# Kernel optimization log

Measured on AMD Instinct MI355X. Metric: run time of the kernel, lower is better.

The kernel has to match this reference:

```python
import math
import jax, jax.numpy as jnp
from jax import lax
import numpy as np

D_MODEL = 2048
BATCH = 8
SEQ = 2048
DEPTH = 4
DEC_BATCH = 4
DEC_SEQ = 8192

N_MIXERS = 3
N_RG_LAYERS = (DEPTH + 2) // 3
N_SSD_LAYERS = (DEPTH + 1) // 3
N_NA_LAYERS = DEPTH // 3
ALPHA = (2 * DEPTH) ** 0.25
BETA = (8 * DEPTH) ** -0.25
LN_EPS = 1e-5
CONV_W = 4
CONV_PAD_L = 1
LRU_W = D_MODEL
LRU_BLOCKS = 8
LRU_BW = LRU_W // LRU_BLOCKS
LRU_C = 8.0
SSD_D_INNER = 2 * D_MODEL
SSD_HEAD_DIM = 64
SSD_HEADS = SSD_D_INNER // SSD_HEAD_DIM
SSD_GROUPS = 8
SSD_STATE = 128
SSD_CHUNK = 128
SSD_CONV_DIM = SSD_D_INNER + 2 * SSD_GROUPS * SSD_STATE
SSD_IN_DIM = SSD_D_INNER + SSD_CONV_DIM + 2 * SSD_HEADS
GRID_W = 64
WIN_H = 8
WIN_W = 16
NA_HEAD_DIM = 128
NA_HEADS = D_MODEL // NA_HEAD_DIM
NA_QBLK = WIN_W
NA_KBLK = 2 * WIN_W
NA_NBLK = GRID_W // NA_QBLK
MLP_HIDDEN = 4 * D_MODEL


def layer_norm(x, g, b):
    xf = x.astype(jnp.float32)
    mu = jnp.mean(xf, axis=-1, keepdims=True)
    xc = xf - mu
    var = jnp.mean(xc * xc, axis=-1, keepdims=True)
    return (xc * lax.rsqrt(var + LN_EPS) * g + b).astype(x.dtype)


def centred_dwconv(x, w, b):
    L = x.shape[1]
    xp = jnp.pad(x, ((0, 0), (CONV_PAD_L, CONV_W - 1 - CONV_PAD_L), (0, 0)))
    y = b
    for k in range(CONV_W):
        y = y + xp[:, k:k + L] * w[k]
    return y


def _lin_combine(left, right):
    a1, b1 = left
    a2, b2 = right
    return a1 * a2, a2 * b1 + b2


def linear_scan(a, b, reverse):
    if reverse:
        a, b = jnp.flip(a, axis=1), jnp.flip(b, axis=1)
    _, h = lax.associative_scan(_lin_combine, (a, b), axis=1)
    return jnp.flip(h, axis=1) if reverse else h


def rglru_mixer(x, w_in, conv_w, conv_b, w_a, b_a, w_x, b_x, lam, w_out):
    bsz, L, _ = x.shape
    gate, u = jnp.split(x @ w_in, 2, axis=-1)
    gate = jax.nn.gelu(gate)
    u = centred_dwconv(u, conv_w, conv_b)
    ub = u.reshape(bsz, L, LRU_BLOCKS, LRU_BW)
    h = jnp.zeros((bsz, L, LRU_W), jnp.float32)
    for d in range(2):
        r = jax.nn.sigmoid(jnp.einsum('blnk,nkj->blnj', ub, w_a[d]).reshape(bsz, L, LRU_W) + b_a[d])
        i = jax.nn.sigmoid(jnp.einsum('blnk,nkj->blnj', ub, w_x[d]).reshape(bsz, L, LRU_W) + b_x[d])
        log_a = -LRU_C * r.astype(jnp.float32) * jax.nn.softplus(-lam[d].astype(jnp.float32))
        a = jnp.exp(log_a)
        inp = jnp.sqrt(-jnp.expm1(2.0 * log_a)) * (i * u).astype(jnp.float32)
        h = h + linear_scan(a, inp, reverse=(d == 1))
    y = (h * gate.astype(jnp.float32)).astype(x.dtype)
    return y @ w_out


def ssd_chunked(xs, dt, A, B, C):
    bsz, L, H, P = xs.shape
    G, N = B.shape[-2:]
    Hg = H // G
    nc = L // SSD_CHUNK
    f32 = jnp.float32
    x = xs.astype(f32).reshape(bsz, nc, SSD_CHUNK, G, Hg, P)
    dt = dt.astype(f32).reshape(bsz, nc, SSD_CHUNK, G, Hg)
    B = B.astype(f32).reshape(bsz, nc, SSD_CHUNK, G, N)
    C = C.astype(f32).reshape(bsz, nc, SSD_CHUNK, G, N)
    xdt = x * dt[..., None]
    a_cum = jnp.cumsum(dt * A.astype(f32).reshape(G, Hg), axis=2)
    causal = jnp.tril(jnp.ones((SSD_CHUNK, SSD_CHUNK), dtype=bool))
    seg = a_cum[:, :, :, None] - a_cum[:, :, None, :]
    decay = jnp.exp(jnp.where(causal[:, :, None, None], seg, -jnp.inf))
    cb = jnp.einsum('bclgn,bcsgn->bclsg', C, B)
    y_diag = jnp.einsum('bclsgh,bcsghp->bclghp', cb[..., None] * decay, xdt)
    decay_end = jnp.exp(a_cum[:, :, -1:] - a_cum)
    states = jnp.einsum('bclgn,bclghp->bcghpn', B, xdt * decay_end[..., None])
    chunk_decay = jnp.exp(a_cum[:, :, -1])

    def carry_step(h, inp):
        st, dec = inp
        return h * dec[..., None, None] + st, h

    h0 = jnp.zeros((bsz, G, Hg, P, N), f32)
    _, h_in = lax.scan(carry_step, h0, (jnp.moveaxis(states, 1, 0), jnp.moveaxis(chunk_decay, 1, 0)))
    h_in = jnp.moveaxis(h_in, 0, 1)
    y_off = jnp.einsum('bclgn,bcghpn->bclghp', C, h_in) * jnp.exp(a_cum)[..., None]
    return (y_diag + y_off).reshape(bsz, L, H, P)


def ssd_mixer(x, w_in, conv_w, conv_b, dt_bias, a_log, d_skip, norm_g, w_out):
    bsz, L, _ = x.shape
    f32 = jnp.float32
    proj = x @ w_in
    z, xbc, dt = jnp.split(proj, [SSD_D_INNER, SSD_D_INNER + SSD_CONV_DIM], axis=-1)
    xbc = jax.nn.silu(centred_dwconv(xbc, conv_w, conv_b))
    xs, Bm, Cm = jnp.split(xbc, [SSD_D_INNER, SSD_D_INNER + SSD_GROUPS * SSD_STATE], axis=-1)
    xs = xs.reshape(bsz, L, SSD_HEADS, SSD_HEAD_DIM)
    Bm = Bm.reshape(bsz, L, SSD_GROUPS, SSD_STATE)
    Cm = Cm.reshape(bsz, L, SSD_GROUPS, SSD_STATE)
    dt = jax.nn.softplus(dt.astype(f32).reshape(bsz, L, 2, SSD_HEADS) + dt_bias.astype(f32))
    A = -jnp.exp(a_log.astype(f32))
    flip = lambda t: jnp.flip(t, axis=1)
    y_f = ssd_chunked(xs, dt[:, :, 0], A[0], Bm, Cm)
    y_b = flip(ssd_chunked(flip(xs), flip(dt[:, :, 1]), A[1], flip(Bm), flip(Cm)))
    y = y_f + y_b + xs.astype(f32) * d_skip.astype(f32)[:, None]
    y = y.reshape(bsz, L, SSD_D_INNER) * jax.nn.silu(z.astype(f32))
    yg = y.reshape(bsz, L, SSD_GROUPS, SSD_D_INNER // SSD_GROUPS)
    yg = yg * lax.rsqrt(jnp.mean(yg * yg, axis=-1, keepdims=True) + LN_EPS)
    y = (yg.reshape(bsz, L, SSD_D_INNER) * norm_g).astype(x.dtype)
    return y @ w_out


def natten_mixer(x, w_qkv, b_qkv, rpb, w_out):
    bsz, L, _ = x.shape
    rows = L // GRID_W
    kh = min(WIN_H, rows)
    qkv = (x @ w_qkv + b_qkv).reshape(bsz, rows, GRID_W, 3, NA_HEADS, NA_HEAD_DIM)
    q = qkv[:, :, :, 0] * (NA_HEAD_DIM ** -0.5)
    k = qkv[:, :, :, 1]
    v = qkv[:, :, :, 2]
    qcol = np.arange(GRID_W).reshape(NA_NBLK, NA_QBLK)
    kstart = np.clip(np.arange(NA_NBLK) * NA_QBLK - WIN_W // 2, 0, GRID_W - NA_KBLK)
    kcol = kstart[:, None] + np.arange(NA_KBLK)
    wstart = np.clip(qcol - WIN_W // 2, 0, GRID_W - WIN_W)
    col_ok = (kcol[:, None, :] >= wstart[..., None]) & (kcol[:, None, :] < wstart[..., None] + WIN_W)
    dx_idx = np.clip(kcol[:, None, :] - qcol[:, :, None] + WIN_W - 1, 0, 2 * WIN_W - 2)
    col_bias = jnp.transpose(rpb[:, :, dx_idx], (0, 2, 3, 1, 4)).astype(jnp.float32)
    kc = k[:, :, kcol]
    vc = v[:, :, kcol]
    q = q.reshape(bsz, rows, NA_NBLK, NA_QBLK, NA_HEADS, NA_HEAD_DIM)

    def row_block(r):
        rs = jnp.clip(r - kh // 2, 0, rows - kh)
        kr = lax.dynamic_slice_in_dim(kc, rs, kh, axis=1)
        vr = lax.dynamic_slice_in_dim(vc, rs, kh, axis=1)
        qr = lax.dynamic_index_in_dim(q, r, axis=1, keepdims=False)
        s = jnp.einsum('bjqhd,bkjchd->bhjqkc', qr, kr).astype(jnp.float32)
        dy_idx = rs + jnp.arange(kh) - r + (WIN_H - 1)
        s = s + jnp.take(col_bias, dy_idx, axis=3)[None]
        s = jnp.where(col_ok[:, :, None, :], s, -jnp.inf)
        p = jax.nn.softmax(s.reshape(bsz, NA_HEADS, NA_NBLK, NA_QBLK, kh * NA_KBLK), axis=-1)
        p = p.reshape(s.shape).astype(vr.dtype)
        return jnp.einsum('bhjqkc,bkjchd->bjqhd', p, vr)

    o = lax.map(row_block, jnp.arange(rows))
    o = jnp.moveaxis(o, 0, 1).reshape(bsz, L, D_MODEL)
    return o @ w_out


def sq_relu_mlp(x, w_up, w_down):
    return jnp.square(jax.nn.relu(x @ w_up)) @ w_down


def setup_inputs(seed: int = 0) -> dict:
    key = jax.random.key(seed)
    ks = iter(jax.random.split(key, 32))
    f32 = jnp.float32

    def nrm(shape, fan_in, scale=1.0):
        return jax.random.normal(next(ks), shape, f32) * (scale * fan_in ** -0.5)

    def small(shape, s=0.01):
        return jax.random.normal(next(ks), shape, f32) * s

    x_prompt = jax.random.normal(next(ks), (BATCH, SEQ, D_MODEL), f32)
    x_sample = jax.random.normal(next(ks), (DEC_BATCH, DEC_SEQ, D_MODEL), f32)
    nR, nS, nN = N_RG_LAYERS, N_SSD_LAYERS, N_NA_LAYERS
    rg_w_in = nrm((nR, D_MODEL, 2 * LRU_W), D_MODEL)
    rg_conv_w = nrm((nR, CONV_W, LRU_W), CONV_W)
    rg_conv_b = small((nR, LRU_W))
    rg_w_a = nrm((nR, 2, LRU_BLOCKS, LRU_BW, LRU_BW), LRU_BW)
    rg_b_a = small((nR, 2, LRU_W))
    rg_w_x = nrm((nR, 2, LRU_BLOCKS, LRU_BW, LRU_BW), LRU_BW)
    rg_b_x = small((nR, 2, LRU_W))
    a0 = jax.random.uniform(next(ks), (nR, 2, LRU_W), f32, minval=0.9, maxval=0.999)
    s0 = a0 ** (1.0 / LRU_C)
    rg_lambda = jnp.log(s0) - jnp.log1p(-s0)
    rg_w_out = nrm((nR, LRU_W, D_MODEL), LRU_W, BETA)
    ssd_w_in = nrm((nS, D_MODEL, SSD_IN_DIM), D_MODEL)
    ssd_conv_w = nrm((nS, CONV_W, SSD_CONV_DIM), CONV_W)
    ssd_conv_b = small((nS, SSD_CONV_DIM))
    dt0 = jnp.exp(jax.random.uniform(next(ks), (nS, 2, SSD_HEADS), f32, minval=math.log(1e-3), maxval=math.log(1e-1)))
    ssd_dt_bias = dt0 + jnp.log(-jnp.expm1(-dt0))
    ssd_a_log = jnp.log(jax.random.uniform(next(ks), (nS, 2, SSD_HEADS), f32, minval=1.0, maxval=16.0))
    ssd_d = 1.0 + small((nS, SSD_HEADS))
    ssd_norm_g = 1.0 + small((nS, SSD_D_INNER))
    ssd_w_out = nrm((nS, SSD_D_INNER, D_MODEL), SSD_D_INNER, BETA)
    na_w_qkv = nrm((nN, D_MODEL, 3 * D_MODEL), D_MODEL)
    na_b_qkv = small((nN, 3 * D_MODEL))
    na_rpb = small((nN, NA_HEADS, 2 * WIN_H - 1, 2 * WIN_W - 1), 0.02)
    na_w_out = nrm((nN, D_MODEL, D_MODEL), D_MODEL, BETA)
    mlp_w_up = nrm((DEPTH, D_MODEL, MLP_HIDDEN), D_MODEL)
    mlp_w_down = nrm((DEPTH, MLP_HIDDEN, D_MODEL), MLP_HIDDEN, BETA)
    ln1_g = 1.0 + small((DEPTH, D_MODEL))
    ln1_b = small((DEPTH, D_MODEL))
    ln2_g = 1.0 + small((DEPTH, D_MODEL))
    ln2_b = small((DEPTH, D_MODEL))
    return {"x_prompt": x_prompt, "x_sample": x_sample,
            "rg_w_in": rg_w_in, "rg_conv_w": rg_conv_w, "rg_conv_b": rg_conv_b,
            "rg_w_a": rg_w_a, "rg_b_a": rg_b_a, "rg_w_x": rg_w_x, "rg_b_x": rg_b_x,
            "rg_lambda": rg_lambda, "rg_w_out": rg_w_out,
            "ssd_w_in": ssd_w_in, "ssd_conv_w": ssd_conv_w, "ssd_conv_b": ssd_conv_b,
            "ssd_dt_bias": ssd_dt_bias, "ssd_a_log": ssd_a_log, "ssd_d": ssd_d,
            "ssd_norm_g": ssd_norm_g, "ssd_w_out": ssd_w_out,
            "na_w_qkv": na_w_qkv, "na_b_qkv": na_b_qkv, "na_rpb": na_rpb, "na_w_out": na_w_out,
            "mlp_w_up": mlp_w_up, "mlp_w_down": mlp_w_down,
            "ln1_g": ln1_g, "ln1_b": ln1_b, "ln2_g": ln2_g, "ln2_b": ln2_b}


# ... rest of the reference not shown
```

## Files before the change

### kernel.hip

```cpp
#include <hip/hip_runtime.h>
#include <cstdio>
#include <cstdint>

#ifndef MK_N_LAUNCHES
#define MK_N_LAUNCHES 1
#endif
#ifndef MK_CHECK
#define MK_CHECK 0
#endif

#define LAS __attribute__((address_space(3)))
#define GAS __attribute__((address_space(1)))
typedef unsigned short bf16;
typedef short bf16x8 __attribute__((ext_vector_type(8)));
typedef short s16x4 __attribute__((ext_vector_type(4)));
typedef float f32x2 __attribute__((ext_vector_type(2)));
typedef float f32x4 __attribute__((ext_vector_type(4)));
typedef float f32x16 __attribute__((ext_vector_type(16)));
typedef unsigned u32x2 __attribute__((ext_vector_type(2)));
typedef unsigned u32x4 __attribute__((ext_vector_type(4)));
typedef __bf16 bf16x2_t __attribute__((ext_vector_type(2)));
typedef short v4i16_t __attribute__((ext_vector_type(4)));
typedef GAS unsigned gu32;

// ... 591 lines not shown
        unsigned outw[16][4];
#pragma unroll
        for (int i = 0; i < 16; ++i) {
            float y[8];
#pragma unroll
            for (int j = 0; j < 8; ++j) y[j] = bias[j];
#pragma unroll
            for (int k = 0; k < 4; ++k) { const u32x4 r = rows[i + k];
                y[0] += w[k][0] * bflo(r.x); y[1] += w[k][1] * bfhi(r.x); y[2] += w[k][2] * bflo(r.y); y[3] += w[k][3] * bfhi(r.y);
                y[4] += w[k][4] * bflo(r.z); y[5] += w[k][5] * bfhi(r.z); y[6] += w[k][6] * bflo(r.w); y[7] += w[k][7] * bfhi(r.w); }
            if (MODE == 1) {
#pragma unroll
                for (int j = 0; j < 8; ++j) y[j] = siluf_(y[j]); }
            outw[i][0] = pk2(y[0], y[1]); outw[i][1] = pk2(y[2], y[3]); outw[i][2] = pk2(y[4], y[5]); outw[i][3] = pk2(y[6], y[7]);
        }
        if (MODE == 0 || c0 >= 4096) {
            bf16* ob; int ldo, cc;
            if (MODE == 0) { ob = out0; ldo = C; cc = c0; } else if (c0 < 5120) { ob = out1; ldo = 1024; cc = c0 - 4096; } else { ob = out2; ldo = 1024; cc = c0 - 5120; }
#pragma unroll
            for (int i = 0; i < 16; ++i) *(u32x4*)(ob + (size_t)(t0 + i) * ldo + cc) = (u32x4){outw[i][0], outw[i][1], outw[i][2], outw[i][3]};
        } else {
            const int chunk = t0 >> 7, s0 = t0 & 127, head = c0 >> 6, p0 = c0 & 63;
            bf16* xb = out0 + ((size_t)(chunk * 64 + head) * 64 + p0) * 128 + s0;
#pragma unroll
            for (int j = 0; j < 8; ++j) {
                unsigned e[8];
#pragma unroll
                for (int q = 0; q < 8; ++q) { const unsigned a = outw[2 * q][j >> 1], b = outw[2 * q + 1][j >> 1];
                    e[q] = (j & 1) ? ((a >> 16) | (b & 0xffff0000u)) : ((a & 0xffffu) | (b << 16)); }
                *(u32x4*)(xb + (size_t)j * 128) = (u32x4){e[0], e[1], e[2], e[3]}; *(u32x4*)(xb + (size_t)j * 128 + 8) = (u32x4){e[4], e[5], e[6], e[7]};
            }
        }
    }
}

__device__ __forceinline__ void p_rg_scan_a(const Frame& F0, const bf16* LA, const bf16* INP, float* HEND, float* PROD) {
    const Frame F = phase_frame(F0);
    for (int it = F.gw; it < 128 * 2 * 4; it += F.ngw) {
        const int cb = it & 3, d = (it >> 2) & 1, ck = it >> 3, c0 = cb * 512 + F.lane * 8;
        const bf16* la = LA + (size_t)d * TG * D + (size_t)ck * 64 * D + c0; const bf16* ip = INP + (size_t)d * TG * D + (size_t)ck * 64 * D + c0;
        float h[8], ls[8];
#pragma unroll
        for (int j = 0; j < 8; ++j) { h[j] = 0.f; ls[j] = 0.f; }
#pragma unroll 8
        for (int i = 0; i < 64; ++i) { const int t = d ? 63 - i : i;
            const u32x4 lw = *(const u32x4*)(la + (size_t)t * D), iw = *(const u32x4*)(ip + (size_t)t * D);
            const float l[8] = {bflo(lw.x), bfhi(lw.x), bflo(lw.y), bfhi(lw.y), bflo(lw.z), bfhi(lw.z), bflo(lw.w), bfhi(lw.w)};
            const float x[8] = {bflo(iw.x), bfhi(iw.x), bflo(iw.y), bfhi(iw.y), bflo(iw.z), bfhi(iw.z), bflo(iw.w), bfhi(iw.w)};
#pragma unroll
            for (int j = 0; j < 8; ++j) { h[j] = __expf(l[j]) * h[j] + x[j]; ls[j] += l[j]; } }
        float* he = HEND + ((size_t)ck * 2 + d) * D + c0; float* pr = PROD + ((size_t)ck * 2 + d) * D + c0;
        *(f32x4*)he = (f32x4){h[0], h[1], h[2], h[3]}; *(f32x4*)(he + 4) = (f32x4){h[4], h[5], h[6], h[7]};
        *(f32x4*)pr = (f32x4){__expf(ls[0]), __expf(ls[1]), __expf(ls[2]), __expf(ls[3])}; *(f32x4*)(pr + 4) = (f32x4){__expf(ls[4]), __expf(ls[5]), __expf(ls[6]), __expf(ls[7])};
    }
}
__device__ __forceinline__ void p_rg_scan_b(const Frame& F0, const float* __restrict__ HEND, const float* __restrict__ PROD, float* __restrict__ HIN, int L) {
    const Frame F = phase_frame(F0);
    const int nck = L / 64, nseq = TG / L, total = nseq * 2 * D;
    for (int e = F.gw * 64 + F.lane; e < total; e += F.ngw * 64) {
        const int c = e % D, d = (e / D) & 1, sq = e / (2 * D);
        float h = 0.f;
        for (int k0 = 0; k0 < nck; k0 += 16) {
            float p[16], he[16];
#pragma unroll
            for (int j = 0; j < 16; ++j) { const int k = k0 + j, ck = sq * nck + (d ? nck - 1 - k : k); const size_t o = ((size_t)ck * 2 + d) * D + c; p[j] = PROD[o]; he[j] = HEND[o]; }
#pragma unroll
            for (int j = 0; j < 16; ++j) { const int k = k0 + j, ck = sq * nck + (d ? nck - 1 - k : k); const size_t o = ((size_t)ck * 2 + d) * D + c; HIN[o] = h; h = p[j] * h + he[j]; }
        }
    }
}
__device__ __forceinline__ void p_rg_scan_c(const Frame& F0, const bf16* LA, const bf16* INP, const float* HIN, const bf16* GATE, bf16* Y) {
    const Frame F = phase_frame(F0);
    for (int it = F.gw; it < 128 * 16; it += F.ngw) {
        const int cb = it & 15, ck = it >> 4, c0 = cb * 128 + F.lane * 2;
        const size_t base = (size_t)ck * 64 * D + c0;
        const unsigned* la0 = (const unsigned*)(LA + base); const unsigned* ip0 = (const unsigned*)(INP + base);
        const unsigned* la1 = (const unsigned*)(LA + (size_t)TG * D + base); const unsigned* ip1 = (const unsigned*)(INP + (size_t)TG * D + base);
        const unsigned* gt = (const unsigned*)(GATE + base); unsigned* yo = (unsigned*)(Y + base);
        f32x2 hf[64];
        { const f32x2 hi = *(const f32x2*)(HIN + ((size_t)ck * 2 + 0) * D + c0); float h0 = hi.x, h1 = hi.y;
#pragma unroll
          for (int t = 0; t < 64; ++t) { const unsigned lw = la0[(size_t)t * (D / 2)], iw = ip0[(size_t)t * (D / 2)];
              h0 = __expf(bflo(lw)) * h0 + bflo(iw); h1 = __expf(bfhi(lw)) * h1 + bfhi(iw); hf[t] = (f32x2){h0, h1}; } }
        { const f32x2 hi = *(const f32x2*)(HIN + ((size_t)ck * 2 + 1) * D + c0); float h0 = hi.x, h1 = hi.y;
#pragma unroll
          for (int i = 0; i < 64; ++i) { const int t = 63 - i; const unsigned lw = la1[(size_t)t * (D / 2)], iw = ip1[(size_t)t * (D / 2)], gw = gt[(size_t)t * (D / 2)];
              h0 = __expf(bflo(lw)) * h0 + bflo(iw); h1 = __expf(bfhi(lw)) * h1 + bfhi(iw);
              yo[(size_t)t * (D / 2)] = pk2((hf[t].x + h0) * bflo(gw), (hf[t].y + h1) * bfhi(gw)); } }
    }
}

constexpr int PB = 272;
__device__ __forceinline__ s16x4 tr_read(const LAS unsigned char* p) { return __builtin_bit_cast(s16x4, __builtin_amdgcn_ds_read_tr16_b64_v4i16((LAS v4i16_t*)p)); }
__device__ __forceinline__ bf16x8 cat8(s16x4 lo, s16x4 hi) { return __builtin_shufflevector(lo, hi, 0, 1, 2, 3, 4, 5, 6, 7); }
__device__ __forceinline__ bf16x8 scale8(bf16x8 v, const float* w) {
    const u32x4 u = __builtin_bit_cast(u32x4, v); u32x4 o;
    o.x = pk2(bflo(u.x) * w[0], bfhi(u.x) * w[1]); o.y = pk2(bflo(u.y) * w[2], bfhi(u.y) * w[3]); o.z = pk2(bflo(u.z) * w[4], bfhi(u.z) * w[5]); o.w = pk2(bflo(u.w) * w[6], bfhi(u.w) * w[7]);
    return __builtin_bit_cast(bf16x8, o);
}
__device__ __forceinline__ bf16x8 scale8s(bf16x8 v, float w) {
    const u32x4 u = __builtin_bit_cast(u32x4, v); u32x4 o;
    o.x = pk2(bflo(u.x) * w, bfhi(u.x) * w); o.y = pk2(bflo(u.y) * w, bfhi(u.y) * w); o.z = pk2(bflo(u.z) * w, bfhi(u.z) * w); o.w = pk2(bflo(u.w) * w, bfhi(u.w) * w);
    return __builtin_bit_cast(bf16x8, o);
}
__device__ __forceinline__ void stage_img(const Frame& F, const bf16* src, int ld, LAS unsigned char* img) {
#pragma unroll
    for (int i = 0; i < 4; ++i) { const int idx = F.tid + 512 * i, r = idx >> 4, ch = idx & 15; *(LAS u32x4*)(img + r * PB + ch * 16) = *(const u32x4*)(src + (size_t)r * ld + ch * 8); }
}
__device__ __forceinline__ void ssd_tables(const Frame& F, const float* DT, int t0, int head, float A0, float A1, LAS float* tab) {
    const int L = F.lane; const float* dp = DT + (size_t)(t0 + 2 * L) * 128 + head;
    const float a0 = dp[0], a1 = dp[128], b0 = dp[64], b1 = dp[128 + 64];
    float sa = a0 + a1, sb = b0 + b1, ia = sa, ib = sb;
#pragma unroll
    for (int o = 1; o < 64; o <<= 1) { const float xa = shfl_lane(ia, (L - o) & 63), xb = shfl_lane(ib, (L - o) & 63); if (L >= o) { ia += xa; ib += xb; } }
    const float totb = shfl_lane(ib, 63);
    const float ea = ia - sa, eb = ib - sb;
    tab[2 * L] = A0 * (ea + a0); tab[2 * L + 1] = A0 * (ea + a0 + a1);
    tab[128 + 2 * L] = A1 * (totb - eb); tab[128 + 2 * L + 1] = A1 * (totb - eb - b0);
    tab[256 + 2 * L] = a0; tab[256 + 2 * L + 1] = a1; tab[384 + 2 * L] = b0; tab[384 + 2 * L + 1] = b1;
}
__device__ __forceinline__ void p_ssd_states(const Frame& F0, const bf16* XT, const bf16* BMt, const float* DT, const float* alog, bf16* ST, float* DEC) {
    const Frame F = phase_frame(F0);
    LAS unsigned char* img = F.lds; LAS float* tab = (LAS float*)(F.lds + 36864 + F.wave * 2048);
    const int L = F.lane, h = L >> 5, l31 = L & 31, q = (L & 15) >> 2, p4 = L & 3, blk = (L >> 4) & 1;
    for (int it = blockIdx.x; it < 64 * 8; it += F.G) {
        const int c = it >> 3, g = it & 7, head = g * 8 + F.wave, t0 = c * 128;
        stage_img(F, BMt + (size_t)t0 * 1024 + g * 128, 1024, img);
        const float A0 = -__expf(alog[head]), A1 = -__expf(alog[64 + head]);
        ssd_tables(F, DT, t0, head, A0, A1, tab);
        __syncthreads();
        const float afe = tab[127], ab0 = tab[128];
        if (L == 0) { DEC[(c * 2 + 0) * 64 + head] = __expf(afe); DEC[(c * 2 + 1) * 64 + head] = __expf(ab0); }
        const bf16* xt = XT + (size_t)(c * 64 + head) * 64 * 128;
#pragma unroll 1
        for (int dir = 0; dir < 2; ++dir) {
            f32x16 acc[4][2];
#pragma unroll
            for (int a = 0; a < 4; ++a)
#pragma unroll
                for (int b = 0; b < 2; ++b)
#pragma unroll
                    for (int r = 0; r < 16; ++r) acc[a][b][r] = 0.f;
            const float eref = dir ? ab0 : afe;
#pragma unroll 2
            for (int ks = 0; ks < 8; ++ks) {
                const int s0 = 16 * ks + 8 * h;
                float w[8];
#pragma unroll
                for (int j = 0; j < 8; ++j) w[j] = __expf(eref - tab[dir * 128 + s0 + j]) * tab[256 + dir * 128 + s0 + j];
                bf16x8 bfr[2];
#pragma unroll
                for (int pt = 0; pt < 2; ++pt) bfr[pt] = scale8(*(const bf16x8*)(xt + (size_t)(32 * pt + l31) * 128 + s0), w);
#pragma unroll
                for (int nt = 0; nt < 4; ++nt) {
                    const LAS unsigned char* ad = img + (16 * ks + 8 * h + q) * PB + (32 * nt + 16 * blk + 4 * p4) * 2;
                    const bf16x8 afr = cat8(tr_read(ad), tr_read(ad + 4 * PB));
#pragma unroll
                    for (int pt = 0; pt < 2; ++pt) acc[nt][pt] = __builtin_amdgcn_mfma_f32_32x32x16_bf16(afr, bfr[pt], acc[nt][pt], 0, 0, 0);
                }
            }
            bf16* st = ST + ((size_t)(c * 2 + dir) * 64 + head) * 8192;
#pragma unroll
            for (int nt = 0; nt < 4; ++nt)
#pragma unroll
                for (int pt = 0; pt < 2; ++pt)
#pragma unroll
                    for (int qd = 0; qd < 4; ++qd) { u32x2 w2; w2.x = pk2(acc[nt][pt][4 * qd], acc[nt][pt][4 * qd + 1]); w2.y = pk2(acc[nt][pt][4 * qd + 2], acc[nt][pt][4 * qd + 3]);
                        *(u32x2*)(st + (size_t)(32 * pt + l31) * 128 + 32 * nt + 8 * qd + 4 * h) = w2; }
        }
        __syncthreads();
    }
}
__device__ __forceinline__ void p_ssd_rec(const Frame& F0, bf16* ST, const float* __restrict__ DEC, int L) {
    const Frame F = phase_frame(F0);
    const int nck = L / 128, nseq = TG / L, total = nseq * 131072;
    for (int e = F.gw * 64 + F.lane; e < total; e += F.ngw * 64) {
        const int oct = e & 1023, head = (e >> 10) & 63, dir = (e >> 16) & 1, sq = e >> 17;
        float hst[8];
#pragma unroll
        for (int j = 0; j < 8; ++j) hst[j] = 0.f;
        for (int k0 = 0; k0 < nck; k0 += 8) {
            u32x4 v[8]; float dec[8];
#pragma unroll
            for (int j = 0; j < 8; ++j) { const int k = k0 + j, c = sq * nck + (dir ? nck - 1 - k : k);
                v[j] = *(const u32x4*)(ST + ((size_t)(c * 2 + dir) * 64 + head) * 8192 + oct * 8); dec[j] = DEC[(c * 2 + dir) * 64 + head]; }
#pragma unroll
            for (int j = 0; j < 8; ++j) { const int k = k0 + j, c = sq * nck + (dir ? nck - 1 - k : k);
                u32x4 o; o.x = pk2(hst[0], hst[1]); o.y = pk2(hst[2], hst[3]); o.z = pk2(hst[4], hst[5]); o.w = pk2(hst[6], hst[7]);
                *(u32x4*)(ST + ((size_t)(c * 2 + dir) * 64 + head) * 8192 + oct * 8) = o;
                const float dc = dec[j]; const u32x4 x = v[j];
                hst[0] = hst[0] * dc + bflo(x.x); hst[1] = hst[1] * dc + bfhi(x.x); hst[2] = hst[2] * dc + bflo(x.y); hst[3] = hst[3] * dc + bfhi(x.y);
                hst[4] = hst[4] * dc + bflo(x.z); hst[5] = hst[5] * dc + bfhi(x.z); hst[6] = hst[6] * dc + bflo(x.w); hst[7] = hst[7] * dc + bfhi(x.w); }
        }
    }
}
__device__ __forceinline__ void p_ssd_out(const Frame& F0, const bf16* XT, const bf16* BMt, const bf16* CMt, const float* DT, const float* alog, const float* dskip, const bf16* ST,
                                          const bf16* ZS, const float* ng, bf16* Y) {
    const Frame F = phase_frame(F0);
    LAS unsigned char* imgB = F.lds; LAS unsigned char* imgC = F.lds + 34816; LAS float* tab = (LAS float*)(F.lds + 69632 + F.wave * 2048); LAS float* part = (LAS float*)(F.lds + 69632 + 16384);
    const int L0 = F.lane;
    for (int it = blockIdx.x; it < 64 * 8; it += F.G) {
        const int c = it >> 3, g = it & 7, head = g * 8 + F.wave, t0 = c * 128;
        stage_img(F, BMt + (size_t)t0 * 1024 + g * 128, 1024, imgB);
        stage_img(F, CMt + (size_t)t0 * 1024 + g * 128, 1024, imgC);
        const float A0 = -__expf(alog[head]), A1 = -__expf(alog[64 + head]), dsk = dskip[head];
        ssd_tables(F, DT, t0, head, A0, A1, tab);
        __syncthreads();
        const bf16* xt = XT + (size_t)(c * 64 + head) * 64 * 128;
#pragma unroll 1
        for (int half = 0; half < 2; ++half) {
            f32x16 acc[2][2];
#pragma unroll
            for (int a = 0; a < 2; ++a)
#pragma unroll
                for (int b = 0; b < 2; ++b)
#pragma unroll
                    for (int r = 0; r < 16; ++r) acc[a][b][r] = 0.f;
            { int L = L0; asm volatile("" : "+v"(L)); const int h = L >> 5, l31 = L & 31;
#pragma unroll 1
            for (int st = 0; st < 4; ++st) {
                bf16x8 xa[2][2];
#pragma unroll
                for (int ks = 0; ks < 2; ++ks)
#pragma unroll
                    for (int pt = 0; pt < 2; ++pt) { const bf16* xp = xt + (size_t)(32 * pt + l31) * 128 + 32 * st + 16 * ks + 4 * h;
                        const s16x4 lo = *(const s16x4*)xp, hi = *(const s16x4*)(xp + 8); xa[ks][pt] = cat8(lo, hi); }
#pragma unroll
                for (int tt = 0; tt < 2; ++tt) {
                    const int tg = 2 * half + tt;
                    f32x16 dg;
#pragma unroll
                    for (int r = 0; r < 16; ++r) dg[r] = 0.f;
#pragma unroll 2
                    for (int kn = 0; kn < 8; ++kn) { const bf16x8 a = *(const LAS bf16x8*)(imgB + (32 * st + l31) * PB + (16 * kn + 8 * h) * 2), b = *(const LAS bf16x8*)(imgC + (32 * tg + l31) * PB + (16 * kn + 8 * h) * 2);
                        dg = __builtin_amdgcn_mfma_f32_32x32x16_bf16(a, b, dg, 0, 0, 0); }
                    const int t = 32 * tg + l31; const float aft = tab[t], abt = tab[128 + t];
                    float v[16];
#pragma unroll
                    for (int qd = 0; qd < 4; ++qd) { const int sb = 32 * st + 8 * qd + 4 * h;
                        const f32x4 afs = *(const LAS f32x4*)(tab + sb), abs_ = *(const LAS f32x4*)(tab + 128 + sb), d0 = *(const LAS f32x4*)(tab + 256 + sb), d1 = *(const LAS f32x4*)(tab + 384 + sb);
#pragma unroll
                        for (int e = 0; e < 4; ++e) { const int s = sb + e; float m = 0.f;
                            if (s <= t) m += __expf(aft - afs[e]) * d0[e];
                            if (s >= t) m += __expf(abt - abs_[e]) * d1[e];
                            float x = dg[4 * qd + e] * m; if (s == t) x += dsk; v[4 * qd + e] = x; } }
                    bf16x8 gf[2];
#pragma unroll
                    for (int ks = 0; ks < 2; ++ks) { u32x4 o; o.x = pk2(v[8 * ks], v[8 * ks + 1]); o.y = pk2(v[8 * ks + 2], v[8 * ks + 3]); o.z = pk2(v[8 * ks + 4], v[8 * ks + 5]); o.w = pk2(v[8 * ks + 6], v[8 * ks + 7]); gf[ks] = __builtin_bit_cast(bf16x8, o); }
#pragma unroll
                    for (int pt = 0; pt < 2; ++pt)
#pragma unroll
                        for (int ks = 0; ks < 2; ++ks) acc[tt][pt] = __builtin_amdgcn_mfma_f32_32x32x16_bf16(xa[ks][pt], gf[ks], acc[tt][pt], 0, 0, 0);
                }
            }
            }
            { int L = L0; asm volatile("" : "+v"(L)); const int h = L >> 5, l31 = L & 31;
#pragma unroll 1
            for (int dir = 0; dir < 2; ++dir) {
                const bf16* hs = ST + ((size_t)(c * 2 + dir) * 64 + head) * 8192;
                float et[2];
#pragma unroll
                for (int tt = 0; tt < 2; ++tt) et[tt] = __expf(tab[dir * 128 + 32 * (2 * half + tt) + l31]);
#pragma unroll 2
                for (int kn = 0; kn < 8; ++kn) {
                    bf16x8 ha[2];
#pragma unroll
                    for (int pt = 0; pt < 2; ++pt) ha[pt] = *(const bf16x8*)(hs + (size_t)(32 * pt + l31) * 128 + 16 * kn + 8 * h);
#pragma unroll
                    for (int tt = 0; tt < 2; ++tt) { const bf16x8 cb = scale8s(*(const LAS bf16x8*)(imgC + (32 * (2 * half + tt) + l31) * PB + (16 * kn + 8 * h) * 2), et[tt]);
#pragma unroll
                        for (int pt = 0; pt < 2; ++pt) acc[tt][pt] = __builtin_amdgcn_mfma_f32_32x32x16_bf16(ha[pt], cb, acc[tt][pt], 0, 0, 0); }
                }
            }
            }
            { int L = L0; asm volatile("" : "+v"(L)); const int h = L >> 5, l31 = L & 31;
#pragma unroll
            for (int tt = 0; tt < 2; ++tt) { const size_t row = (size_t)(t0 + 32 * (2 * half + tt) + l31); float ssq = 0.f;
#pragma unroll
                for (int pt = 0; pt < 2; ++pt)
#pragma unroll
                    for (int qd = 0; qd < 4; ++qd) { const u32x2 z = *(const u32x2*)(ZS + row * SSD_DI + head * 64 + 32 * pt + 8 * qd + 4 * h);
                        const float y0 = acc[tt][pt][4 * qd] * bflo(z.x), y1 = acc[tt][pt][4 * qd + 1] * bfhi(z.x), y2 = acc[tt][pt][4 * qd + 2] * bflo(z.y), y3 = acc[tt][pt][4 * qd + 3] * bfhi(z.y);
                        acc[tt][pt][4 * qd] = y0; acc[tt][pt][4 * qd + 1] = y1; acc[tt][pt][4 * qd + 2] = y2; acc[tt][pt][4 * qd + 3] = y3; ssq += (y0 * y0 + y1 * y1) + (y2 * y2 + y3 * y3); }
                ssq += shfl_lane(ssq, L ^ 32);
                if (h == 0) part[F.wave * 64 + 32 * tt + l31] = ssq; }
            __syncthreads();
#pragma unroll
            for (int tt = 0; tt < 2; ++tt) { const int tl = 32 * tt + l31; const size_t row = (size_t)(t0 + 64 * half + tl); float tot = 0.f;
#pragma unroll
                for (int w = 0; w < 8; ++w) tot += part[w * 64 + tl];
                const float rstd = rsqrtf(tot * (1.0f / 512.0f) + LN_EPS);
#pragma unroll
                for (int pt = 0; pt < 2; ++pt)
#pragma unroll
                    for (int qd = 0; qd < 4; ++qd) { const int cc = head * 64 + 32 * pt + 8 * qd + 4 * h; const f32x4 gg = *(const f32x4*)(ng + cc);
                        u32x2 o; o.x = pk2(acc[tt][pt][4 * qd] * rstd * gg.x, acc[tt][pt][4 * qd + 1] * rstd * gg.y); o.y = pk2(acc[tt][pt][4 * qd + 2] * rstd * gg.z, acc[tt][pt][4 * qd + 3] * rstd * gg.w);
                        *(u32x2*)(Y + row * SSD_DI + cc) = o; } }
            }
            __syncthreads();
        }
    }
}

__device__ __forceinline__ void p_natt(const Frame& F0, const bf16* Q, const bf16* Kb, const bf16* V, const float* rpb, bf16* O, int L) {
    const Frame F = phase_frame(F0);
    LAS unsigned char* vimg = F.lds;
    LAS float* rp = (LAS float*)(F.lds + 4 * 64 * PB);
    const int Ln = F.lane, g = Ln >> 4, l15 = Ln & 15, q4 = l15 >> 2, p4 = Ln & 3;
    const int rps = L / 64, hh = F.wave >> 2, j = F.wave & 3;
    const int kstart = (j == 0) ? 0 : (j == 1 ? 8 : (j == 2 ? 24 : 32));
    for (int it = blockIdx.x; it < 128 * 8; it += F.G) {
        const int hp = it & 7, grow = it >> 3, sq = grow / rps, r = grow % rps;
        int rs = r - 4; rs = rs < 0 ? 0 : (rs > rps - 8 ? rps - 8 : rs);
        const int head = 2 * hp + hh;
        const size_t rowbase = (size_t)sq * rps * 64;
        for (int i = F.tid; i < 2 * 465; i += NTHR) { const int a = i / 465, b = i % 465; rp[a * 480 + b] = rpb[(size_t)(2 * hp + a) * 465 + b]; }
        u32x4 vreg[4];
#pragma unroll
        for (int i = 0; i < 4; ++i) { const int idx = F.tid + 512 * i, a = idx >> 10, key = (idx >> 4) & 63, ch = idx & 15;
            vreg[i] = *(const u32x4*)(V + (rowbase + (size_t)(rs + 0) * 64 + key) * D + (2 * hp + a) * 128 + ch * 8); }
#pragma unroll
        for (int i = 0; i < 4; ++i) { const int idx = F.tid + 512 * i, a = idx >> 10, key = (idx >> 4) & 63, ch = idx & 15; *(LAS u32x4*)(vimg + ((0 * 2 + a) * 64 + key) * PB + ch * 16) = vreg[i]; }
        const int qcol = 16 * j + l15;
        bf16x8 qf[4];
#pragma unroll
        for (int kd = 0; kd < 4; ++kd) qf[kd] = *(const bf16x8*)(Q + (rowbase + (size_t)r * 64 + qcol) * D + head * 128 + 32 * kd + 8 * g);
        __syncthreads();
        int wst = qcol - 8; wst = wst < 0 ? 0 : (wst > 48 ? 48 : wst);
        float sc[16][4]; float mx = -3.0e38f;
#pragma unroll
        for (int kt = 0; kt < 16; ++kt) { const int kr = kt >> 1, kc0 = kstart + 16 * (kt & 1);
            f32x4 a4 = {0.f, 0.f, 0.f, 0.f};
            const bf16* kp = Kb + (rowbase + (size_t)(rs + kr) * 64 + kc0 + l15) * D + head * 128 + 8 * g;
#pragma unroll
            for (int kd = 0; kd < 4; ++kd) { const bf16x8 kf = *(const bf16x8*)(kp + 32 * kd); a4 = __builtin_amdgcn_mfma_f32_16x16x32_bf16(kf, qf[kd], a4, 0, 0, 0); }
            const int dy = rs + kr - r + 7;
#pragma unroll
            for (int e = 0; e < 4; ++e) { const int kcol = kc0 + 4 * g + e; const bool ok = (kcol >= wst) && (kcol < wst + 16);
                int dx = kcol - qcol + 15; dx = dx < 0 ? 0 : (dx > 30 ? 30 : dx);
                const float s = ok ? a4[e] + rp[hh * 480 + dy * 31 + dx] : -3.0e38f; sc[kt][e] = s; mx = fmaxf(mx, s); } }
        mx = fmaxf(mx, shfl_lane(mx, Ln ^ 16)); mx = fmaxf(mx, shfl_lane(mx, Ln ^ 32));
        float lsum = 0.f;
#pragma unroll
        for (int kt = 0; kt < 16; ++kt)
#pragma unroll
            for (int e = 0; e < 4; ++e) { const float p = __expf(sc[kt][e] - mx); sc[kt][e] = p; lsum += p; }
        lsum += shfl_lane(lsum, Ln ^ 16); lsum += shfl_lane(lsum, Ln ^ 32);
        const float inv = 1.0f / lsum;
        f32x4 oacc[8];
#pragma unroll
        for (int dt = 0; dt < 8; ++dt) oacc[dt] = (f32x4){0.f, 0.f, 0.f, 0.f};
#pragma unroll
        for (int kk = 0; kk < 8; ++kk) {
            if (kk + 1 < 8) {
#pragma unroll
                for (int i = 0; i < 4; ++i) { const int idx = F.tid + 512 * i, a = idx >> 10, key = (idx >> 4) & 63, ch = idx & 15;
                    vreg[i] = *(const u32x4*)(V + (rowbase + (size_t)(rs + kk + 1) * 64 + key) * D + (2 * hp + a) * 128 + ch * 8); } }
            u32x4 pw; pw.x = pk2(sc[2 * kk][0], sc[2 * kk][1]); pw.y = pk2(sc[2 * kk][2], sc[2 * kk][3]); pw.z = pk2(sc[2 * kk + 1][0], sc[2 * kk + 1][1]); pw.w = pk2(sc[2 * kk + 1][2], sc[2 * kk + 1][3]);
            const bf16x8 pf = __builtin_bit_cast(bf16x8, pw);
            const LAS unsigned char* vb = vimg + (((kk & 1) * 2 + hh) * 64) * PB;
#pragma unroll
            for (int dt = 0; dt < 8; ++dt) { const LAS unsigned char* ad = vb + (kstart + 4 * g + q4) * PB + (16 * dt + 4 * p4) * 2;
                const bf16x8 vf = cat8(tr_read(ad), tr_read(ad + 16 * PB));
                oacc[dt] = __builtin_amdgcn_mfma_f32_16x16x32_bf16(vf, pf, oacc[dt], 0, 0, 0); }
            if (kk + 1 < 8) {
#pragma unroll
                for (int i = 0; i < 4; ++i) { const int idx = F.tid + 512 * i, a = idx >> 10, key = (idx >> 4) & 63, ch = idx & 15; *(LAS u32x4*)(vimg + ((((kk + 1) & 1) * 2 + a) * 64 + key) * PB + ch * 16) = vreg[i]; }
            }
            __syncthreads();
        }
        bf16* op = O + (rowbase + (size_t)r * 64 + qcol) * D + head * 128 + 4 * g;
#pragma unroll
        for (int dt = 0; dt < 8; ++dt) { u32x2 o; o.x = pk2(oacc[dt][0] * inv, oacc[dt][1] * inv); o.y = pk2(oacc[dt][2] * inv, oacc[dt][3] * inv); *(u32x2*)(op + 16 * dt) = o; }
    }
}

struct Args { const float* in[29]; float* out; unsigned char* ws; int g_lo, g_hi, l_lo, l_hi, ph, pad; };

__global__ void __launch_bounds__(NTHR, 2) enc_fwd(Args args) {
    extern __shared__ __attribute__((aligned(16))) unsigned char lds[];
    Frame F;
    F.lds = (LAS unsigned char*)lds;
    F.tid = threadIdx.x; F.lane = F.tid & 63; F.wave = __builtin_amdgcn_readfirstlane(F.tid >> 6);
    F.G = gridDim.x; F.gw = blockIdx.x * NWAVES + F.wave; F.ngw = F.G * NWAVES;
    unsigned char* ws = args.ws;
    gu32* ctl = (gu32*)(ws + WS_CTL);
    for (int u = F.tid; u < (LDS_BYTES - LDSCTL_OFF) / 4; u += NTHR) ((LAS unsigned*)(F.lds + LDSCTL_OFF))[u] = 0u;
    __syncthreads();
    const int ph = args.ph;
    XcdBarrier bar; bar.bar = (unsigned*)(ctl + CW_BAR); bar.x = 0; bar.st = nullptr;
    if (ph < 0) bar = xcd_barrier_post((unsigned*)(ctl + CW_BAR), (volatile LAS unsigned*)(F.lds + MISC_OFF) + 8);
#define RUN(k) (ph < 0 || ph == (k))
#ifndef PROBE_MASK
#define PROBE_MASK 0
#endif
#define NREP(bit) (((PROBE_MASK >> (bit)) & 1) ? 2 : 1)
#define REPEAT(bit) _Pragma("unroll 1") for (int rep = 0; rep < NREP(bit); ++rep)
    float* XDUM = (float*)(ws + WS_SCR + S_DUM); bf16* XBDUM = (bf16*)(ws + WS_SCR + S_DUM + 64 * MiB);
#define GRID_BAR() do { if (ph < 0) xcd_barrier(bar); } while (0)

    bf16* Wb = (bf16*)(ws + WS_W);
    unsigned char* scr = ws + WS_SCR;
    bf16* XB = (bf16*)(scr + S_XB); bf16* YB = (bf16*)(scr + S_YB); bf16* HB = (bf16*)(scr + S_HID);
    LAS unsigned char* ring = F.lds;

    if (RUN(0) && args.g_lo == 0 && args.l_lo == 0) { p_prologue(F, args.in, Wb, (float*)(ws + WS_SPT), (bf16*)(scr + S_XB0)); GRID_BAR(); }

    for (int grp = args.g_lo; grp < args.g_hi; ++grp) {
        float* X = args.out + (size_t)grp * TG * D;
        const int L = grp < 2 ? 2048 : 8192;
        const float* Xin0 = grp < 2 ? args.in[0] + (size_t)grp * TG * D : args.in[1] + (size_t)(grp - 2) * TG * D;
        const bf16* XB0g = (const bf16*)(scr + S_XB0) + (size_t)grp * TG * D;
        for (int layer = args.l_lo; layer < args.l_hi; ++layer) {
            const int kind = layer % 3, jl = layer / 3;
            int Kout = 2048; const bf16* Wout; const bf16* XA = layer == 0 ? XB0g : XB;
            if (kind == 0) {
                bf16* GATE = (bf16*)(scr + S_RG_GATE); bf16* URAW = (bf16*)(scr + S_RG_URAW); bf16* U = (bf16*)(scr + S_RG_U); bf16* LA = (bf16*)(scr + S_RG_LA); bf16* INP = (bf16*)(scr + S_RG_INP);
                float* HEND = (float*)(scr + S_RG_HEND); float* PROD = (float*)(scr + S_RG_PROD); float* HIN = (float*)(scr + S_RG_HIN);
                if (RUN(10)) REPEAT(1) { pg8::Gemm g{XA, Wb + W_RGIN + (size_t)jl * 4096 * 2048, 2048, 2048, 2048, 0}; pg8::StaticOrder S; S.init(TG, 4096, F.G, (int)blockIdx.x);
                    pg8::EpiRgIn E{GATE, URAW}; pg8::gemm_phase<pg8::EpiRgIn>(ring, g, S, E); GRID_BAR(); }
                if (RUN(11)) REPEAT(3) { p_conv<0>(F, URAW, 2048, L, args.in[3] + (size_t)jl * 4 * 2048, args.in[4] + (size_t)jl * 2048, U, nullptr, nullptr); GRID_BAR(); }
                if (RUN(12)) REPEAT(1) { pg8::Gemm g{U, Wb + W_RGGATE + (size_t)jl * 32 * 65536, 2048, 256, 256, 1}; pg8::StaticOrder S; S.init(TG, 32 * 256, F.G, (int)blockIdx.x);
                    pg8::EpiRgGates E{U, LA, INP, args.in[6] + (size_t)jl * 2 * 2048, args.in[8] + (size_t)jl * 2 * 2048, (const float*)(ws + WS_SPT) + (size_t)jl * 2 * 2048};
                    pg8::gemm_phase<pg8::EpiRgGates>(ring, g, S, E); GRID_BAR(); }
                if (RUN(13)) REPEAT(3) { p_rg_scan_a(F, LA, INP, HEND, PROD); GRID_BAR(); }
                if (RUN(14)) REPEAT(3) { p_rg_scan_b(F, HEND, PROD, HIN, L); GRID_BAR(); }
                if (RUN(15)) REPEAT(3) { p_rg_scan_c(F, LA, INP, HIN, GATE, YB); GRID_BAR(); }
                Wout = Wb + W_RGOUT + (size_t)jl * 2048 * 2048;
            } else if (kind == 1) {
                bf16* ZS = (bf16*)(scr + S_SSD_ZS); bf16* XBCR = (bf16*)(scr + S_SSD_XBCR); bf16* XT = (bf16*)(scr + S_SSD_XT); bf16* BMt = (bf16*)(scr + S_SSD_BM); bf16* CMt = (bf16*)(scr + S_SSD_CM);
                float* DT = (float*)(scr + S_SSD_DT); float* DEC = (float*)(scr + S_SSD_DEC); bf16* ST = (bf16*)(scr + S_SSD_ST);
                if (RUN(20)) REPEAT(1) { pg8::Gemm g{XA, Wb + W_SSDIN, 2048, 2048, 2048, 0}; pg8::StaticOrder S; S.init(TG, SSD_NIN_PAD, F.G, (int)blockIdx.x);
                    pg8::EpiSsdIn E{ZS, XBCR, DT, args.in[14]}; pg8::gemm_phase<pg8::EpiSsdIn>(ring, g, S, E); GRID_BAR(); }
                if (RUN(21)) REPEAT(4) { p_conv<1>(F, XBCR, SSD_XBC, L, args.in[12], args.in[13], XT, BMt, CMt); GRID_BAR(); }
                if (RUN(22)) REPEAT(4) { p_ssd_states(F, XT, BMt, DT, args.in[15], ST, DEC); GRID_BAR(); }
                if (RUN(23)) { p_ssd_rec(F, ST, DEC, L); GRID_BAR(); }
                if (RUN(24)) REPEAT(4) { p_ssd_out(F, XT, BMt, CMt, DT, args.in[15], args.in[16], ST, ZS, args.in[17], YB); GRID_BAR(); }
                Wout = Wb + W_SSDOUT; Kout = 4096;
            } else {
                bf16* Qb = (bf16*)(scr + S_NA_Q); bf16* Kb = (bf16*)(scr + S_NA_K); bf16* Vb = (bf16*)(scr + S_NA_V);
                if (RUN(30)) REPEAT(1) { pg8::Gemm g{XA, Wb + W_NAQKV, 2048, 2048, 2048, 0}; pg8::StaticOrder S; S.init(TG, 6144, F.G, (int)blockIdx.x);
                    pg8::EpiQkv E{Qb, args.in[20]}; pg8::gemm_phase<pg8::EpiQkv>(ring, g, S, E); GRID_BAR(); }
                if (RUN(31)) REPEAT(5) { p_natt(F, Qb, Kb, Vb, args.in[21], YB, L); GRID_BAR(); }
                Wout = Wb + W_NAOUT;
            }
            unsigned long long* xslot = (unsigned long long*)(ws + WS_XSLOT); unsigned* pcnt = (unsigned*)(ctl + CW_SEAM); unsigned* ptmo = (unsigned*)(ctl + CW_TMO);
            const unsigned ep = (unsigned)((grp * DEPTH + layer) * 2);
            if (RUN(40)) { pg8::Gemm g{YB, Wout, Kout, Kout, Kout, 0}; pg8::StaticOrder S; S.init(TG, D, F.G, (int)blockIdx.x);
                pg8::EpiResidLn E{layer == 0 ? Xin0 : X, X, XB, args.in[25] + (size_t)layer * D, args.in[26] + (size_t)layer * D, ALPHA, xslot, pcnt, 64u * (ep + 1u), ptmo};
                pg8::gemm_phase<pg8::EpiResidLn>(ring, g, S, E); GRID_BAR(); }
            if (RUN(42)) REPEAT(6) { pg8::Gemm g{XB, Wb + W_UP + (size_t)layer * 8192 * 2048, 2048, 2048, 2048, 0}; pg8::StaticOrder S; S.init(TG, HID, F.G, (int)blockIdx.x);
                pg8::EpiRelu2 E{HB, HID}; pg8::gemm_phase<pg8::EpiRelu2>(ring, g, S, E); GRID_BAR(); }
            if (RUN(43)) { pg8::Gemm g{HB, Wb + W_DOWN + (size_t)layer * 2048 * 8192, 8192, 8192, 8192, 0}; pg8::StaticOrder S; S.init(TG, D, F.G, (int)blockIdx.x);
                pg8::EpiResidLn E{X, X, XB, args.in[27] + (size_t)layer * D, args.in[28] + (size_t)layer * D, ALPHA, xslot, pcnt, 64u * (ep + 2u), ptmo};
                pg8::gemm_phase<pg8::EpiResidLn>(ring, g, S, E); GRID_BAR(); }
        }
    }
#undef RUN
#undef GRID_BAR
}

extern "C" void kernel_launch(void* const* d_in, const int* in_sizes, int n_in, void* d_out, int out_size, void* d_ws, size_t ws_size, hipStream_t stream) {
    static int grid = 0;
    if (grid == 0) {
        if (n_in != 29 || out_size != NGROUP * TG * D || ws_size < WS_NEED) { fprintf(stderr, "kernel_launch: unexpected problem (n_in %d, out %d, ws %zu, need %zu)\n", n_in, out_size, ws_size, (size_t)WS_NEED); grid = -1; return; }
        int dev = 0, cus = 0, per_cu = 0;
        if (hipGetDevice(&dev) != hipSuccess || hipDeviceGetAttribute(&cus, hipDeviceAttributeMultiprocessorCount, dev) != hipSuccess) { grid = -1; return; }
        if (hipFuncSetAttribute((const void*)enc_fwd, hipFuncAttributeMaxDynamicSharedMemorySize, LDS_BYTES) != hipSuccess) { fprintf(stderr, "kernel_launch: hipFuncSetAttribute failed\n"); grid = -1; return; }
        if (hipOccupancyMaxActiveBlocksPerMultiprocessor(&per_cu, (const void*)enc_fwd, NTHR, LDS_BYTES) != hipSuccess || per_cu < 1) { fprintf(stderr, "kernel_launch: occupancy query says %d\n", per_cu); }
        (void)hipGetLastError();
        grid = cus;
        if (grid != 256) { fprintf(stderr, "kernel_launch: built for 256 CUs (one 256x256 tile per workgroup in the fused LayerNorm phases), got %d\n", cus); grid = -1; return; }
    }
    if (grid < 0) return;
    (void)hipMemsetAsync((char*)d_ws + WS_CTL, 0, CTL_ZERO_BYTES, stream);
    Args a{};
    for (int i = 0; i < 29; ++i) a.in[i] = (const float*)d_in[i];
    a.out = (float*)d_out; a.ws = (unsigned char*)d_ws; a.pad = 0;
#if MK_N_LAUNCHES == 1
    a.g_lo = 0; a.g_hi = NGROUP; a.l_lo = 0; a.l_hi = DEPTH; a.ph = -1;
    hipLaunchKernelGGL(enc_fwd, dim3(grid), dim3(NTHR), LDS_BYTES, stream, a);
#else
    auto launch = [&](int g, int l, int ph) { a.g_lo = g; a.g_hi = g + 1; a.l_lo = l; a.l_hi = l + 1; a.ph = ph; hipLaunchKernelGGL(enc_fwd, dim3(grid), dim3(NTHR), LDS_BYTES, stream, a); };
    launch(0, 0, 0);
    for (int g = 0; g < NGROUP; ++g) {
        for (int l = 0; l < DEPTH; ++l) {
            const int kind = l % 3;
            if (kind == 0) for (int p = 10; p <= 15; ++p) launch(g, l, p);
            else if (kind == 1) for (int p = 20; p <= 24; ++p) launch(g, l, p);
            else for (int p = 30; p <= 31; ++p) launch(g, l, p);
            launch(g, l, 40); launch(g, l, 42); launch(g, l, 43);
        }
    }
#endif
}
```

Before: 23.87 ms.

## Restructure neighbourhood attention to share staged K/V rows across query rows

```diff
diff --git a/kernel.hip b/kernel.hip
--- a/kernel.hip
+++ b/kernel.hip
@@ -917,76 +917,90 @@
     }
 }
 
+constexpr int NA_STG = 2 * 64 * PB;
 __device__ __forceinline__ void p_natt(const Frame& F0, const bf16* Q, const bf16* Kb, const bf16* V, const float* rpb, bf16* O, int L) {
     const Frame F = phase_frame(F0);
-    LAS unsigned char* vimg = F.lds;
-    LAS float* rp = (LAS float*)(F.lds + 4 * 64 * PB);
+    LAS unsigned char* ringb = F.lds;
+    LAS float* rp = (LAS float*)(F.lds + 3 * NA_STG);
     const int Ln = F.lane, g = Ln >> 4, l15 = Ln & 15, q4 = l15 >> 2, p4 = Ln & 3;
-    const int rps = L / 64, hh = F.wave >> 2, j = F.wave & 3;
-    const int kstart = (j == 0) ? 0 : (j == 1 ? 8 : (j == 2 ? 24 : 32));
-    for (int it = blockIdx.x; it < 128 * 8; it += F.G) {
-        const int hp = it & 7, grow = it >> 3, sq = grow / rps, r = grow % rps;
-        int rs = r - 4; rs = rs < 0 ? 0 : (rs > rps - 8 ? rps - 8 : rs);
-        const int head = 2 * hp + hh;
+    const int rps = L / 64, nrb = 128 / 4;
+    const int wrow = F.wave >> 1, chf = F.wave & 1;
+    for (int it = blockIdx.x; it < nrb * 16; it += F.G) {
+        const int head = it & 15, rb = it >> 4, grow0 = rb * 4, sq = grow0 / rps, r0 = grow0 % rps;
         const size_t rowbase = (size_t)sq * rps * 64;
-        for (int i = F.tid; i < 2 * 465; i += NTHR) { const int a = i / 465, b = i % 465; rp[a * 480 + b] = rpb[(size_t)(2 * hp + a) * 465 + b]; }
-        u32x4 vreg[4];
-#pragma unroll
-        for (int i = 0; i < 4; ++i) { const int idx = F.tid + 512 * i, a = idx >> 10, key = (idx >> 4) & 63, ch = idx & 15;
-            vreg[i] = *(const u32x4*)(V + (rowbase + (size_t)(rs + 0) * 64 + key) * D + (2 * hp + a) * 128 + ch * 8); }
-#pragma unroll
-        for (int i = 0; i < 4; ++i) { const int idx = F.tid + 512 * i, a = idx >> 10, key = (idx >> 4) & 63, ch = idx & 15; *(LAS u32x4*)(vimg + ((0 * 2 + a) * 64 + key) * PB + ch * 16) = vreg[i]; }
-        const int qcol = 16 * j + l15;
-        bf16x8 qf[4];
-#pragma unroll
-        for (int kd = 0; kd < 4; ++kd) qf[kd] = *(const bf16x8*)(Q + (rowbase + (size_t)r * 64 + qcol) * D + head * 128 + 32 * kd + 8 * g);
+        int klo = r0 - 4; klo = klo < 0 ? 0 : (klo > rps - 8 ? rps - 8 : klo);
+        int khi = r0 + 3 - 4; khi = khi < 0 ? 0 : (khi > rps - 8 ? rps - 8 : khi); khi += 7;
+        const int nst = khi - klo + 1;
+        const int r = r0 + wrow; int rs = r - 4; rs = rs < 0 ? 0 : (rs > rps - 8 ? rps - 8 : rs);
+        for (int i = F.tid; i < 465; i += NTHR) rp[i] = rpb[(size_t)head * 465 + i];
+        u32x4 st0[4], st1[4];
+        auto gload = [&](u32x4 (&d)[4], int s) {
+#pragma unroll
+            for (int i = 0; i < 2; ++i) { const int idx = F.tid + 512 * i, key = idx >> 4, ch = idx & 15; const size_t off = (rowbase + (size_t)(klo + s) * 64 + key) * D + head * 128 + ch * 8;
+                d[i] = *(const u32x4*)(Kb + off); d[2 + i] = *(const u32x4*)(V + off); } };
+        auto lstore = [&](const u32x4 (&d)[4], int s) { LAS unsigned char* b = ringb + (s % 3) * NA_STG;
+#pragma unroll
+            for (int i = 0; i < 2; ++i) { const int idx = F.tid + 512 * i, key = idx >> 4, ch = idx & 15; *(LAS u32x4*)(b + key * PB + ch * 16) = d[i]; *(LAS u32x4*)(b + 64 * PB + key * PB + ch * 16) = d[2 + i]; } };
+        gload(st0, 0); gload(st1, 1);
+        bf16x8 qf[2][4];
+#pragma unroll
+        for (int jt = 0; jt < 2; ++jt)
+#pragma unroll
+            for (int kd = 0; kd < 4; ++kd) qf[jt][kd] = *(const bf16x8*)(Q + (rowbase + (size_t)r * 64 + 16 * (2 * chf + jt) + l15) * D + head * 128 + 32 * kd + 8 * g);
+        lstore(st0, 0); lstore(st1, 1);
+        gload(st0, 2); if (nst > 3) gload(st1, 3);
+        float mrun[2] = {-3.0e38f, -3.0e38f}, lrun[2] = {0.f, 0.f};
+        f32x4 oacc[2][8];
+#pragma unroll
+        for (int jt = 0; jt < 2; ++jt)
+#pragma unroll
+            for (int dt = 0; dt < 8; ++dt) oacc[jt][dt] = (f32x4){0.f, 0.f, 0.f, 0.f};
         __syncthreads();
-        int wst = qcol - 8; wst = wst < 0 ? 0 : (wst > 48 ? 48 : wst);
-        float sc[16][4]; float mx = -3.0e38f;
-#pragma unroll
-        for (int kt = 0; kt < 16; ++kt) { const int kr = kt >> 1, kc0 = kstart + 16 * (kt & 1);
-            f32x4 a4 = {0.f, 0.f, 0.f, 0.f};
-            const bf16* kp = Kb + (rowbase + (size_t)(rs + kr) * 64 + kc0 + l15) * D + head * 128 + 8 * g;
-#pragma unroll
-            for (int kd = 0; kd < 4; ++kd) { const bf16x8 kf = *(const bf16x8*)(kp + 32 * kd); a4 = __builtin_amdgcn_mfma_f32_16x16x32_bf16(kf, qf[kd], a4, 0, 0, 0); }
-            const int dy = rs + kr - r + 7;
-#pragma unroll
-            for (int e = 0; e < 4; ++e) { const int kcol = kc0 + 4 * g + e; const bool ok = (kcol >= wst) && (kcol < wst + 16);
-                int dx = kcol - qcol + 15; dx = dx < 0 ? 0 : (dx > 30 ? 30 : dx);
-                const float s = ok ? a4[e] + rp[hh * 480 + dy * 31 + dx] : -3.0e38f; sc[kt][e] = s; mx = fmaxf(mx, s); } }
-        mx = fmaxf(mx, shfl_lane(mx, Ln ^ 16)); mx = fmaxf(mx, shfl_lane(mx, Ln ^ 32));
-        float lsum = 0.f;
-#pragma unroll
-        for (int kt = 0; kt < 16; ++kt)
-#pragma unroll
-            for (int e = 0; e < 4; ++e) { const float p = __expf(sc[kt][e] - mx); sc[kt][e] = p; lsum += p; }
-        lsum += shfl_lane(lsum, Ln ^ 16); lsum += shfl_lane(lsum, Ln ^ 32);
-        const float inv = 1.0f / lsum;
-        f32x4 oacc[8];
-#pragma unroll
-        for (int dt = 0; dt < 8; ++dt) oacc[dt] = (f32x4){0.f, 0.f, 0.f, 0.f};
-#pragma unroll
-        for (int kk = 0; kk < 8; ++kk) {
-            if (kk + 1 < 8) {
-#pragma unroll
-                for (int i = 0; i < 4; ++i) { const int idx = F.tid + 512 * i, a = idx >> 10, key = (idx >> 4) & 63, ch = idx & 15;
-                    vreg[i] = *(const u32x4*)(V + (rowbase + (size_t)(rs + kk + 1) * 64 + key) * D + (2 * hp + a) * 128 + ch * 8); } }
-            u32x4 pw; pw.x = pk2(sc[2 * kk][0], sc[2 * kk][1]); pw.y = pk2(sc[2 * kk][2], sc[2 * kk][3]); pw.z = pk2(sc[2 * kk + 1][0], sc[2 * kk + 1][1]); pw.w = pk2(sc[2 * kk + 1][2], sc[2 * kk + 1][3]);
-            const bf16x8 pf = __builtin_bit_cast(bf16x8, pw);
-            const LAS unsigned char* vb = vimg + (((kk & 1) * 2 + hh) * 64) * PB;
-#pragma unroll
-            for (int dt = 0; dt < 8; ++dt) { const LAS unsigned char* ad = vb + (kstart + 4 * g + q4) * PB + (16 * dt + 4 * p4) * 2;
-                const bf16x8 vf = cat8(tr_read(ad), tr_read(ad + 16 * PB));
-                oacc[dt] = __builtin_amdgcn_mfma_f32_16x16x32_bf16(vf, pf, oacc[dt], 0, 0, 0); }
-            if (kk + 1 < 8) {
-#pragma unroll
-                for (int i = 0; i < 4; ++i) { const int idx = F.tid + 512 * i, a = idx >> 10, key = (idx >> 4) & 63, ch = idx & 15; *(LAS u32x4*)(vimg + ((((kk + 1) & 1) * 2 + a) * 64 + key) * PB + ch * 16) = vreg[i]; }
+#pragma unroll 1
+        for (int s = 0; s < nst; ++s) {
+            const int kr = klo + s;
+            const LAS unsigned char* kb = ringb + (s % 3) * NA_STG; const LAS unsigned char* vb = kb + 64 * PB;
+            if (kr >= rs && kr <= rs + 7) {
+                const int dy = kr - r + 7;
+                int Lq = Ln; asm volatile("" : "+v"(Lq));
+                const int g = Lq >> 4, l15 = Lq & 15, q4 = l15 >> 2, p4 = Lq & 3;
+#pragma unroll
+                for (int jt = 0; jt < 2; ++jt) {
+                    const int j = 2 * chf + jt, kstart = (j == 0) ? 0 : (j == 1 ? 8 : (j == 2 ? 24 : 32)), qcol = 16 * j + l15;
+                    int wst = qcol - 8; wst = wst < 0 ? 0 : (wst > 48 ? 48 : wst);
+                    f32x4 sA = {0.f, 0.f, 0.f, 0.f}, sB = {0.f, 0.f, 0.f, 0.f};
+                    const LAS unsigned char* ka = kb + (kstart + 8 * q4 + p4) * PB + 16 * g;
+#pragma unroll
+                    for (int kd = 0; kd < 4; ++kd) { const bf16x8 fa = *(const LAS bf16x8*)(ka + 64 * kd), fb = *(const LAS bf16x8*)(ka + 4 * PB + 64 * kd);
+                        sA = __builtin_amdgcn_mfma_f32_16x16x32_bf16(fa, qf[jt][kd], sA, 0, 0, 0); sB = __builtin_amdgcn_mfma_f32_16x16x32_bf16(fb, qf[jt][kd], sB, 0, 0, 0); }
+                    float sv[8]; float mx = mrun[jt];
+#pragma unroll
+                    for (int e = 0; e < 8; ++e) { const int kcol = kstart + 8 * g + e; const bool ok = (kcol >= wst) && (kcol < wst + 16);
+                        int dx = kcol - qcol + 15; dx = dx < 0 ? 0 : (dx > 30 ? 30 : dx);
+                        const float x = (e < 4 ? sA[e] : sB[e - 4]) + rp[dy * 31 + dx]; sv[e] = ok ? x : -3.0e38f; mx = fmaxf(mx, sv[e]); }
+                    mx = fmaxf(mx, shfl_lane(mx, Lq ^ 16)); mx = fmaxf(mx, shfl_lane(mx, Lq ^ 32));
+                    const float alpha = __expf(mrun[jt] - mx); mrun[jt] = mx;
+                    float ps = 0.f;
+#pragma unroll
+                    for (int e = 0; e < 8; ++e) { sv[e] = __expf(sv[e] - mx); ps += sv[e]; }
+                    ps += shfl_lane(ps, Lq ^ 16); ps += shfl_lane(ps, Lq ^ 32);
+                    lrun[jt] = lrun[jt] * alpha + ps;
+                    u32x4 pw; pw.x = pk2(sv[0], sv[1]); pw.y = pk2(sv[2], sv[3]); pw.z = pk2(sv[4], sv[5]); pw.w = pk2(sv[6], sv[7]);
+                    const bf16x8 pf = __builtin_bit_cast(bf16x8, pw);
+                    const LAS unsigned char* va = vb + (kstart + 8 * g + q4) * PB + 8 * p4;
+#pragma unroll
+                    for (int dt = 0; dt < 8; ++dt) { const bf16x8 vf = cat8(tr_read(va + 32 * dt), tr_read(va + 4 * PB + 32 * dt));
+                        oacc[jt][dt] = oacc[jt][dt] * alpha; oacc[jt][dt] = __builtin_amdgcn_mfma_f32_16x16x32_bf16(vf, pf, oacc[jt][dt], 0, 0, 0); }
+                }
             }
+            if (s + 2 < nst) { if (s & 1) lstore(st1, s + 2); else lstore(st0, s + 2); }
+            if (s + 4 < nst) { if (s & 1) gload(st1, s + 4); else gload(st0, s + 4); }
             __syncthreads();
         }
-        bf16* op = O + (rowbase + (size_t)r * 64 + qcol) * D + head * 128 + 4 * g;
-#pragma unroll
-        for (int dt = 0; dt < 8; ++dt) { u32x2 o; o.x = pk2(oacc[dt][0] * inv, oacc[dt][1] * inv); o.y = pk2(oacc[dt][2] * inv, oacc[dt][3] * inv); *(u32x2*)(op + 16 * dt) = o; }
+#pragma unroll
+        for (int jt = 0; jt < 2; ++jt) { const float inv = frcp_(lrun[jt]); bf16* op = O + (rowbase + (size_t)r * 64 + 16 * (2 * chf + jt) + l15) * D + head * 128 + 4 * g;
+#pragma unroll
+            for (int dt = 0; dt < 8; ++dt) { u32x2 o; o.x = pk2(oacc[jt][dt][0] * inv, oacc[jt][dt][1] * inv); o.y = pk2(oacc[jt][dt][2] * inv, oacc[jt][dt][3] * inv); *(u32x2*)(op + 16 * dt) = o; } }
     }
 }
 
```

Result: no change. 23.82 ms (-0.2%).
